# Kernel tuning notes

Measured on AMD Instinct MI355X. Metric: run time of the kernel, lower is better.

The kernel has to match this reference:

```python
import functools
import jax
import jax.numpy as jnp
from jax import lax

D_MODEL = 1024
BATCH = 2
SEQ = 8192
DEPTH = 1
DEC_BATCH = 128
DEC_SEQ = 1
PAST_LEN = 8192
PAGE_SIZE = 128

D_RNN = 1280
RNN_BLOCKS = 16
RNN_BLOCK = D_RNN // RNN_BLOCKS
CONV_W = 4
LRU_C = 8.0
N_HEADS = 16
QK_NOPE = 64
QK_ROPE = 32
V_HEAD = 64
Q_LORA = 384
KV_LORA = 256
ROPE_THETA = 10000.0
SM_SCALE = (QK_NOPE + QK_ROPE) ** -0.5
Q_BLOCK = 128
D_FF = 2816
D_PLE = 256
EPS = 1e-6
O_XR = D_RNN
O_YR = O_XR + D_RNN
O_Q = O_YR + Q_LORA
O_KV = O_Q + KV_LORA
O_KR = O_KV + QK_ROPE
O_GA = O_KR + D_MODEL
D_IN = O_GA + D_MODEL


def rmsnorm(x, g):
    xf = x.astype(jnp.float32)
    y = xf * lax.rsqrt(jnp.mean(xf * xf, axis=-1, keepdims=True) + EPS)
    return (y * g.astype(jnp.float32)).astype(x.dtype)


def swiglu(u, w_gate, w_up, w_down):
    return (jax.nn.silu(u @ w_gate) * (u @ w_up)) @ w_down


def rope(x, pos):
    half = QK_ROPE // 2
    freqs = ROPE_THETA ** (-jnp.arange(half, dtype=jnp.float32) / half)
    ang = pos.astype(jnp.float32)[:, None] * freqs[None, :]
    cos = jnp.cos(ang)[:, None, :]
    sin = jnp.sin(ang)[:, None, :]
    xf = x.astype(jnp.float32)
    x1, x2 = xf[..., :half], xf[..., half:]
    return jnp.concatenate([x1 * cos - x2 * sin, x1 * sin + x2 * cos], axis=-1).astype(x.dtype)


def causal_conv(x, buf, w, b):
    s = x.shape[1]
    xe = jnp.concatenate([buf.astype(x.dtype), x], axis=1)
    y = b + xe[:, 0:s] * w[0]
    for k in range(1, CONV_W):
        y = y + xe[:, k:k + s] * w[k]
    return y, xe[:, -(CONV_W - 1):]


def rg_lru(x, h0, w_a, b_a, w_i, b_i, lam):
    bsz, s, _ = x.shape
    xb = x.reshape(bsz, s, RNN_BLOCKS, RNN_BLOCK)
    r = jax.nn.sigmoid(jnp.einsum('bsnc,ncd->bsnd', xb, w_a) + b_a).reshape(bsz, s, D_RNN)
    gi = jax.nn.sigmoid(jnp.einsum('bsnc,ncd->bsnd', xb, w_i) + b_i).reshape(bsz, s, D_RNN)
    log_a = -LRU_C * r.astype(jnp.float32) * jax.nn.softplus(-lam.astype(jnp.float32))
    a = jnp.exp(log_a)
    mult = jnp.sqrt(-jnp.expm1(2.0 * log_a))
    bt = mult * (gi * x).astype(jnp.float32)
    bt = bt.at[:, 0].add(a[:, 0] * h0.astype(jnp.float32))

    def combine(left, right):
        a1, b1 = left
        a2, b2 = right
        return a1 * a2, a2 * b1 + b2

    _, h = lax.associative_scan(combine, (a, bt), axis=1)
    return h.astype(x.dtype), h[:, -1].astype(h0.dtype)


def mla_project(cq_in, kv_in, kr_in, pos, q_norm, w_uq, w_qr, kv_norm, w_uk):
    cq = rmsnorm(cq_in, q_norm)
    q_nope = jnp.einsum('bsr,rhd->bshd', cq, w_uq)
    q_rope = rope(jnp.einsum('bsr,rhd->bshd', cq, w_qr), pos)
    ckv = rmsnorm(kv_in, kv_norm)
    k_rope = rope(kr_in[:, :, None, :], pos)[:, :, 0]
    q_abs = jnp.einsum('bshd,rhd->bshr', q_nope, w_uk)
    return q_abs, q_rope, ckv, k_rope


def mla_scores(q_abs, q_rope, ckv, krope):
    s = jnp.einsum('bqhr,bkr->bhqk', q_abs, ckv) + jnp.einsum('bqhd,bkd->bhqk', q_rope, krope)
    return s.astype(jnp.float32) * SM_SCALE


def mla_attend_prompt(q_abs, q_rope, ckv, krope):
    bsz, s = q_abs.shape[0], q_abs.shape[1]
    nb = s // Q_BLOCK
    qa = q_abs.reshape(bsz, nb, Q_BLOCK, N_HEADS, KV_LORA).transpose(1, 0, 2, 3, 4)
    qr = q_rope.reshape(bsz, nb, Q_BLOCK, N_HEADS, QK_ROPE).transpose(1, 0, 2, 3, 4)
    kpos = jnp.arange(s)

    def block(args):
        qa_b, qr_b, start = args
        sc = mla_scores(qa_b, qr_b, ckv, krope)
        qpos = start + jnp.arange(Q_BLOCK)
        sc = jnp.where(kpos[None, :] <= qpos[:, None], sc, -jnp.inf)
        p = jax.nn.softmax(sc, axis=-1).astype(ckv.dtype)
        return jnp.einsum('bhqk,bkr->bqhr', p, ckv)

    o = lax.map(block, (qa, qr, jnp.arange(nb) * Q_BLOCK))
    return o.transpose(1, 0, 2, 3, 4).reshape(bsz, s, N_HEADS, KV_LORA)


def mla_attend_sample(q_abs, q_rope, ckv_new, kr_new, ckv_pool, kr_pool, page_table):
    bd, q = q_abs.shape[0], q_abs.shape[1]
    ckv_past = ckv_pool[page_table].reshape(bd, -1, KV_LORA).astype(ckv_new.dtype)
    kr_past = kr_pool[page_table].reshape(bd, -1, QK_ROPE).astype(kr_new.dtype)
    s_past = mla_scores(q_abs, q_rope, ckv_past, kr_past)
    s_new = mla_scores(q_abs, q_rope, ckv_new, kr_new)
    s_new = jnp.where(jnp.tril(jnp.ones((q, q), dtype=bool)), s_new, -jnp.inf)
    n_past = s_past.shape[-1]
    p = jax.nn.softmax(jnp.concatenate([s_past, s_new], axis=-1), axis=-1).astype(ckv_new.dtype)
    return (jnp.einsum('bhqk,bkr->bqhr', p[..., :n_past], ckv_past)
            + jnp.einsum('bhqk,bkr->bqhr', p[..., n_past:], ckv_new))


def decoder_layer(x, p, pos, h0, conv_buf, attend, lw):
    u = rmsnorm(x, lw['ffn1_pre'])
    x = x + 0.5 * rmsnorm(swiglu(u, lw['ffn1_w_gate'], lw['ffn1_w_up'], lw['ffn1_w_down']), lw['ffn1_post'])
    u = rmsnorm(x, lw['mix_pre'])
    z = u @ lw['w_in']
    xr, yr, cq_in, kv_in, kr_in = z[..., :O_XR], z[..., O_XR:O_YR], z[..., O_YR:O_Q], z[..., O_Q:O_KV], z[..., O_KV:O_KR]
    g_a, g_b = z[..., O_KR:O_GA], z[..., O_GA:D_IN]
    xc, conv_new = causal_conv(xr, conv_buf, lw['conv_w'], lw['conv_b'])
    hseq, h_last = rg_lru(xc, h0, lw['lru_w_a'], lw['lru_b_a'], lw['lru_w_i'], lw['lru_b_i'], lw['lru_lambda'])
    y_a = (hseq * jax.nn.gelu(yr)) @ lw['w_branch_rnn']
    q_abs, q_rope, ckv, krope = mla_project(cq_in, kv_in, kr_in, pos, lw['q_norm'], lw['w_uq'], lw['w_qr'], lw['kv_norm'], lw['w_uk'])
    o_lat = attend(q_abs, q_rope, ckv, krope)
    o = jnp.einsum('bshr,rhv->bshv', o_lat, lw['w_uv'])
    y_b = o.reshape(o.shape[0], o.shape[1], N_HEADS * V_HEAD) @ lw['w_branch_attn']
    m = jax.nn.sigmoid(g_a) * y_a + jax.nn.sigmoid(g_b) * y_b
    x = x + rmsnorm(m @ lw['w_out'], lw['mix_post'])
    u = rmsnorm(x, lw['ffn2_pre'])
    x = x + 0.5 * rmsnorm(swiglu(u, lw['ffn2_w_gate'], lw['ffn2_w_up'], lw['ffn2_w_down']), lw['ffn2_post'])
    e = jax.nn.sigmoid(x @ lw['ple_gate']) * (p @ lw['ple_proj'])
    x = x + rmsnorm(e, lw['ple_post'])
    return x, (ckv, krope, h_last, conv_new)


def setup_inputs(seed: int = 0) -> dict:
    key = jax.random.key(seed)
    ks = list(jax.random.split(key, 64))
    f32 = jnp.float32

    def nrm(shape, scale):
        return jax.random.normal(ks.pop(), shape, f32) * scale

    def gain(n):
        return 1.0 + nrm((DEPTH, n), 0.05)

    n_pages = PAST_LEN // PAGE_SIZE
    n_used = DEC_BATCH * n_pages
    n_pool = (n_used * 5) // 4
    page_table = jax.random.permutation(ks.pop(), n_pool)[:n_used].reshape(DEC_BATCH, n_pages).astype(jnp.int32)
    a0 = jax.random.uniform(ks.pop(), (DEPTH, D_RNN), f32, 0.9, 0.999)
    lru_lambda = jnp.log(a0) - jnp.log1p(-a0)
    return {
        'x_prompt': nrm((BATCH, SEQ, D_MODEL), 1.0),
        'x_sample': nrm((DEC_BATCH, DEC_SEQ, D_MODEL), 1.0),
        'p_prompt': nrm((DEPTH, BATCH, SEQ, D_PLE), 1.0),
        'p_sample': nrm((DEPTH, DEC_BATCH, DEC_SEQ, D_PLE), 1.0),
        'cache_ckv': nrm((DEPTH, n_pool, PAGE_SIZE, KV_LORA), 1.0),
        'cache_krope': nrm((DEPTH, n_pool, PAGE_SIZE, QK_ROPE), 1.0),
        'state_h': nrm((DEPTH, DEC_BATCH, D_RNN), 0.5),
        'state_conv': nrm((DEPTH, DEC_BATCH, CONV_W - 1, D_RNN), 1.0),
        'page_table': page_table,
        'ffn1_pre': gain(D_MODEL),
        'ffn1_w_gate': nrm((DEPTH, D_MODEL, D_FF), D_MODEL ** -0.5),
        'ffn1_w_up': nrm((DEPTH, D_MODEL, D_FF), D_MODEL ** -0.5),
        'ffn1_w_down': nrm((DEPTH, D_FF, D_MODEL), D_FF ** -0.5),
        'ffn1_post': gain(D_MODEL),
        'mix_pre': gain(D_MODEL),
        'w_in': nrm((DEPTH, D_MODEL, D_IN), D_MODEL ** -0.5),
        'conv_w': nrm((DEPTH, CONV_W, D_RNN), CONV_W ** -0.5),
        'conv_b': nrm((DEPTH, D_RNN), 0.02),
        'lru_w_a': nrm((DEPTH, RNN_BLOCKS, RNN_BLOCK, RNN_BLOCK), RNN_BLOCK ** -0.5),
        'lru_b_a': nrm((DEPTH, RNN_BLOCKS, RNN_BLOCK), 0.02),
        'lru_w_i': nrm((DEPTH, RNN_BLOCKS, RNN_BLOCK, RNN_BLOCK), RNN_BLOCK ** -0.5),
        'lru_b_i': nrm((DEPTH, RNN_BLOCKS, RNN_BLOCK), 0.02),
        'lru_lambda': lru_lambda,
        'w_branch_rnn': nrm((DEPTH, D_RNN, D_MODEL), D_RNN ** -0.5),
        'q_norm': gain(Q_LORA),
        'w_uq': nrm((DEPTH, Q_LORA, N_HEADS, QK_NOPE), Q_LORA ** -0.5),
        'w_qr': nrm((DEPTH, Q_LORA, N_HEADS, QK_ROPE), Q_LORA ** -0.5),
        'kv_norm': gain(KV_LORA),
        'w_uk': nrm((DEPTH, KV_LORA, N_HEADS, QK_NOPE), KV_LORA ** -0.5),
        'w_uv': nrm((DEPTH, KV_LORA, N_HEADS, V_HEAD), KV_LORA ** -0.5),
        'w_branch_attn': nrm((DEPTH, N_HEADS * V_HEAD, D_MODEL), (N_HEADS * V_HEAD) ** -0.5),
        'w_out': nrm((DEPTH, D_MODEL, D_MODEL), D_MODEL ** -0.5),
        'mix_post': gain(D_MODEL),
        'ffn2_pre': gain(D_MODEL),
        'ffn2_w_gate': nrm((DEPTH, D_MODEL, D_FF), D_MODEL ** -0.5),
        'ffn2_w_up': nrm((DEPTH, D_MODEL, D_FF), D_MODEL ** -0.5),
        'ffn2_w_down': nrm((DEPTH, D_FF, D_MODEL), D_FF ** -0.5),
        'ffn2_post': gain(D_MODEL),
        'ple_gate': nrm((DEPTH, D_MODEL, D_MODEL), D_MODEL ** -0.5),
        'ple_proj': nrm((DEPTH, D_PLE, D_MODEL), D_PLE ** -0.5),
        'ple_post': gain(D_MODEL),
    }


def reference(x_prompt, x_sample, p_prompt, p_sample, cache_ckv, cache_krope, state_h, state_conv, page_table,
              ffn1_pre, ffn1_w_gate, ffn1_w_up, ffn1_w_down, ffn1_post,
              mix_pre, w_in, conv_w, conv_b, lru_w_a, lru_b_a, lru_w_i, lru_b_i, lru_lambda, w_branch_rnn,
              q_norm, w_uq, w_qr, kv_norm, w_uk, w_uv, w_branch_attn, w_out, mix_post,
              ffn2_pre, ffn2_w_gate, ffn2_w_up, ffn2_w_down, ffn2_post,
              ple_gate, ple_proj, ple_post):
    bsz = x_prompt.shape[0]
    pos_prompt = jnp.arange(x_prompt.shape[1], dtype=jnp.int32)
# ... rest of the reference not shown
```

## Files before the change

### kernel.hip

```cpp
#include <hip/hip_runtime.h>
#include <cstdio>
#include <cstdint>

#define GAS __attribute__((address_space(1)))
#define LAS __attribute__((address_space(3)))
typedef unsigned short bf16;
typedef short bf16x8 __attribute__((ext_vector_type(8)));
typedef short s16x4 __attribute__((ext_vector_type(4)));
typedef float f32x2 __attribute__((ext_vector_type(2)));
typedef float f32x4 __attribute__((ext_vector_type(4)));
typedef float f32x16 __attribute__((ext_vector_type(16)));
typedef unsigned u32x2 __attribute__((ext_vector_type(2)));
typedef unsigned u32x4 __attribute__((ext_vector_type(4)));
typedef __bf16 bf16x2_t __attribute__((ext_vector_type(2)));

constexpr int DM = 1024, SEQ = 8192, NBATCH = 2, MP = NBATCH * SEQ, NS = 128, MT = 16640, NMT = MT / 256;
constexpr int DFF = 2816, DRNN = 1280, NBLK = 16, BLK = 80, QL = 384, KVL = 256, ROPE = 32, NH = 16;
constexpr int DPLE = 256, DIN = 5280, ZW = 5376;
constexpr int Z_XR = 0, Z_YR = 1280, Z_CQ = 2560, Z_KV = 2944, Z_KR = 3200, Z_GA = 3328, Z_GB = 4352;
constexpr int QW = 1536, KVW = 2048;
constexpr int PAGE = 128, NPAGES = 64;
constexpr float EPS = 1e-6f;
constexpr float C2 = 0.10206207261596577f * 1.4426950408889634f;
constexpr size_t O_Y = 0, O_CKV_P = 16908288, O_KR_P = 21102592, O_H_P = 21626880, O_CONV_P = 21629440, O_CKV_S = 21637120, O_KR_S = 21669888, O_H_S = 21673984, O_CONV_S = 21837824, O_END = 22329344;
// ... 145 lines not shown
            while ((unsigned)__builtin_amdgcn_readfirstlane(__hip_atomic_load(c0, __ATOMIC_RELAXED, __HIP_MEMORY_SCOPE_AGENT)) < 32u) { __builtin_amdgcn_s_sleep(1); if (++sp > (1u << 20)) break; }
            __builtin_amdgcn_fence(__ATOMIC_ACQUIRE, "agent"); }
        asm volatile("s_waitcnt vmcnt(0) lgkmcnt(0)" ::: "memory"); __builtin_amdgcn_s_barrier(); asm volatile("" ::: "memory");
        if (lane < 32) { float t = 0.f;
#pragma unroll
            for (int k = 0; k < 4; ++k) t += __hip_atomic_load(slot + k, __ATOMIC_RELAXED, __HIP_MEMORY_SCOPE_AGENT);
            S[row] = c / sqrtf(t * (1.f / 1024.f) + 1e-6f); }
        asm volatile("s_waitcnt vmcnt(0) lgkmcnt(0)" ::: "memory"); __builtin_amdgcn_s_barrier(); asm volatile("" ::: "memory");
    }
    __device__ __forceinline__ void fused(f32x4 (&acc)[2][2][4][2], const Unit& u, int wr, int wc, int fr, int fq, LAS unsigned char* lds, int wid, int lane) const {
        const LAS float* S = (const LAS float*)(lds + 4096);
        if constexpr (PRE == 1) {
#pragma unroll
            for (int bj = 0; bj < 2; ++bj)
#pragma unroll
                for (int ai = 0; ai < 2; ++ai)
#pragma unroll
                    for (int m = 0; m < 4; ++m) { const size_t off = (size_t)(u.pm * BM + ai * HALF + wr * 64 + m * 16 + fr) * 1024 + u.pn * BM + bj * HALF + wc * 32 + 8 * fq;
                        const u32x4 zq = *(const u32x4*)(aux + off); f32x4 v0 = acc[ai][bj][m][0], v1 = acc[ai][bj][m][1];
#pragma unroll
                        for (int j = 0; j < 4; ++j) { v0[j] = sigmoid_f(v0[j]); v1[j] = sigmoid_f(v1[j]); }
                        acc[ai][bj][m][0] = v0 * (f32x4){bflo(zq.x), bfhi(zq.x), bflo(zq.y), bfhi(zq.y)}; acc[ai][bj][m][1] = v1 * (f32x4){bflo(zq.z), bfhi(zq.z), bflo(zq.w), bfhi(zq.w)}; }
        }
        u32x4 xres[1][2][4];
        if constexpr (SRC != 0) {
#pragma unroll
            for (int bj = 0; bj < 1; ++bj)
#pragma unroll
                for (int ai = 0; ai < 2; ++ai)
#pragma unroll
                    for (int m = 0; m < 4; ++m) xres[bj][ai][m] = *(const u32x4*)((SRC == 1 ? XR : XN) + (size_t)(u.pm * BM + ai * HALF + wr * 64 + m * 16 + fr) * 1024 + u.pn * BM + bj * HALF + wc * 32 + 8 * fq);
        }
        stats(acc, u, wr, wc, fr, fq, lds, wid, lane, 0, coef);
#pragma unroll
        for (int bj = 0; bj < 2; ++bj) {
            const int col = u.pn * BM + bj * HALF + wc * 32 + 8 * fq;
            const f32x4 g0 = *(const f32x4*)(gpost + col), g1 = *(const f32x4*)(gpost + col + 4);
#pragma unroll
            for (int ai = 0; ai < 2; ++ai)
#pragma unroll
                for (int m = 0; m < 4; ++m) {
                    const int rl = ai * HALF + wr * 64 + m * 16 + fr; const size_t off = (size_t)(u.pm * BM + rl) * 1024 + col; const float r = S[rl];
                    f32x4 x0, x1;
                    if constexpr (SRC == 0) { x0 = *(const f32x4*)(xin + off); x1 = *(const f32x4*)(xin + off + 4); }
                    else { const u32x4 w = bj == 0 ? xres[0][ai][m] : *(const u32x4*)((SRC == 1 ? XR : XN) + off); x0 = (f32x4){bflo(w.x), bfhi(w.x), bflo(w.y), bfhi(w.y)}; x1 = (f32x4){bflo(w.z), bfhi(w.z), bflo(w.w), bfhi(w.w)}; }
                    x0 = x0 + acc[ai][bj][m][0] * g0 * r; x1 = x1 + acc[ai][bj][m][1] * g1 * r;
                    acc[ai][bj][m][0] = x0; acc[ai][bj][m][1] = x1;
                    if constexpr (NEXT == 0) { *(f32x4*)(Y + off) = x0; *(f32x4*)(Y + off + 4) = x1; }
                    else { u32x4 w; w.x = pk2(x0[0], x0[1]); w.y = pk2(x0[2], x0[3]); w.z = pk2(x1[0], x1[1]); w.w = pk2(x1[2], x1[3]); *(u32x4*)((NEXT == 1 ? XR : XN) + off) = w; }
                }
        }
        if constexpr (NEXT == 1) {
            stats(acc, u, wr, wc, fr, fq, lds, wid, lane, 1, 1.f);
#pragma unroll
            for (int bj = 0; bj < 2; ++bj) {
                const int col = u.pn * BM + bj * HALF + wc * 32 + 8 * fq;
                const f32x4 g0 = *(const f32x4*)(gpre + col), g1 = *(const f32x4*)(gpre + col + 4);
#pragma unroll
                for (int ai = 0; ai < 2; ++ai)
#pragma unroll
                    for (int m = 0; m < 4; ++m) {
                        const int rl = ai * HALF + wr * 64 + m * 16 + fr; const size_t off = (size_t)(u.pm * BM + rl) * 1024 + col; const float r = S[rl];
                        const f32x4 x0 = acc[ai][bj][m][0] * g0 * r, x1 = acc[ai][bj][m][1] * g1 * r;
                        u32x4 w; w.x = pk2(x0[0], x0[1]); w.y = pk2(x0[2], x0[3]); w.z = pk2(x1[0], x1[1]); w.w = pk2(x1[2], x1[3]); *(u32x4*)(XN + off) = w;
                    }
            }
        }
    }
};
template <class EpiT, class Sched, bool ALIGN_EPI = false, bool SP2 = false>
__device__ __forceinline__ void gemm_phase(LAS unsigned char* lds, const Gemm g, const Sched& S, const EpiT& E, int wv) {
    int tid_ = TIDW(wv); asm volatile("" : "+v"(tid_));
    const int tid = tid_, wid = __builtin_amdgcn_readfirstlane(tid >> 6), lane = tid & 63, wr = wid >> 2, wc = wid & 3, fr = lane & 15, fq = lane >> 4;
    const int K = g.K, nt = K / BK;
    unsigned voffA[2], voffB[2];
#pragma unroll
    for (int i = 0; i < 2; ++i) { int R, C; stage_rc(tid * 16 + i * 8192, R, C); const int Rb = EpiT::PERM ? ((R & ~31) + perm32(R & 31)) : R;
        voffA[i] = (unsigned)(R * K + C) * 2u; voffB[i] = (unsigned)(Rb * K + C) * 2u; }
    const size_t kstep = (size_t)(BK * 2);
    const size_t hstep = (size_t)HALF * K * 2;
    const size_t tstep = 2 * hstep;
    const unsigned ldsw = (unsigned)wid * 1024u;
    const int aoff = lds_byte(wr * 64 + fr, fq * 8), boff = lds_byte(wc * 32 + fr, fq * 8);
#define PG8_SA(b, h) (((b) * 2 + (h)) * HTB)
#define PG8_SB(b, h) ((4 + (b) * 2 + (h)) * HTB)
#define PG8_STAGE(bufoff, gbase, voff) do { _Pragma("unroll") for (int _i = 0; _i < 2; ++_i) \
        __builtin_amdgcn_global_load_lds((const unsigned*)((const char*)(gbase) + (voff)[_i]), (LAS unsigned*)(lds + (bufoff) + ldsw + _i * 8192), 16, 0, 0); } while (0)
#define PG8_LDA(dst, b, h) do { _Pragma("unroll") for (int m = 0; m < 4; ++m) _Pragma("unroll") for (int k = 0; k < 2; ++k) dst[m][k] = *(const LAS bf16x8*)(lds + PG8_SA(b, h) + aoff + m * 2048 + k * 1024); } while (0)
#define PG8_LDB(dst, b, h) do { _Pragma("unroll") for (int n = 0; n < 2; ++n) _Pragma("unroll") for (int k = 0; k < 2; ++k) dst[n][k] = *(const LAS bf16x8*)(lds + PG8_SB(b, h) + boff + n * 2048 + k * 1024); } while (0)
#define PG8_MMA(ai, bj, At, Bt) do { __builtin_amdgcn_s_setprio(1); _Pragma("unroll") for (int m = 0; m < 4; ++m) _Pragma("unroll") for (int n = 0; n < 2; ++n) _Pragma("unroll") for (int k = 0; k < 2; ++k) \
        acc[ai][bj][m][n] = __builtin_amdgcn_mfma_f32_16x16x32_bf16(Bt[n][k], At[m][k], acc[ai][bj][m][n], 0, 0, 0); __builtin_amdgcn_s_setprio(0); } while (0)
#define PG8_WAIT_V(n) asm volatile("s_waitcnt vmcnt(" #n ")" ::: "memory")
#define PG8_WAIT_L(n) asm volatile("s_waitcnt lgkmcnt(" #n ")" ::: "memory")
#define PG8_BAR __builtin_amdgcn_s_barrier()
#define PG8_SCHED __builtin_amdgcn_sched_barrier(0)
    Unit cur, nxt; int ui = 0;
    if (!S.next(0, cur)) return;
    f32x4 acc[2][2][4][2];
#pragma unroll
    for (int a = 0; a < 2; ++a)
#pragma unroll
        for (int b = 0; b < 2; ++b)
#pragma unroll
            for (int m = 0; m < 4; ++m)
#pragma unroll
                for (int n = 0; n < 2; ++n) acc[a][b][m][n] = (f32x4){0.f, 0.f, 0.f, 0.f};
    bf16x8 At[4][2], B0[2][2], B1[2][2];
    const char* cA = (const char*)g.A + (size_t)cur.pm * tstep; const char* cB = (const char*)g.Bt + (size_t)cur.pn * tstep;
    S.a_ready(cur);
    if constexpr (SP2) {
        PG8_STAGE(PG8_SB(0, 0), cB, voffB); PG8_STAGE(PG8_SB(0, 1), cB + hstep, voffB); PG8_STAGE(PG8_SA(0, 0), cA, voffA); PG8_STAGE(PG8_SA(0, 1), cA + hstep, voffA);
        if (wr == 1) PG8_BAR;
        PG8_WAIT_V(2); PG8_BAR;
        PG8_STAGE(PG8_SB(1, 0), cB + kstep, voffB); PG8_STAGE(PG8_SA(1, 0), cA + kstep, voffA); PG8_STAGE(PG8_SB(1, 1), cB + hstep + kstep, voffB);
        PG8_WAIT_V(6); PG8_BAR;
    } else {
        PG8_STAGE(PG8_SB(0, 0), cB, voffB); PG8_STAGE(PG8_SA(0, 0), cA, voffA); PG8_STAGE(PG8_SB(0, 1), cB + hstep, voffB); PG8_STAGE(PG8_SA(0, 1), cA + hstep, voffA);
        if (wr == 1) PG8_BAR;
        PG8_WAIT_V(4); PG8_BAR;
        PG8_STAGE(PG8_SB(1, 0), cB + kstep, voffB); PG8_STAGE(PG8_SA(1, 0), cA + kstep, voffA); PG8_STAGE(PG8_SB(1, 1), cB + hstep + kstep, voffB);
        PG8_WAIT_V(6); PG8_BAR;
    }
    for (;;) {
        const bool has_next = S.next(ui + 1, nxt);
        const char* nA = has_next ? (const char*)g.A + (size_t)nxt.pm * tstep : cA; const char* nB = has_next ? (const char*)g.Bt + (size_t)nxt.pn * tstep : cB;
        for (int t = 0; t < nt; t += 2) {
            const bool last = (t == nt - 2);
            const char* a1 = cA + (size_t)(t + 1) * kstep;
            const char* a2 = last ? nA : cA + (size_t)(t + 2) * kstep; const char* b2 = last ? nB : cB + (size_t)(t + 2) * kstep;
            const char* a3 = a2 + kstep; const char* b3 = b2 + kstep;
            if (last && has_next) S.a_ready(nxt);
            if constexpr (SP2) {
            PG8_LDB(B0, 0, 0); PG8_LDB(B1, 0, 1); PG8_SCHED; PG8_LDA(At, 0, 0); PG8_STAGE(PG8_SA(1, 1), a1 + hstep, voffA);
            PG8_WAIT_V(8); PG8_WAIT_L(0); PG8_BAR; PG8_MMA(0, 0, At, B0); PG8_MMA(0, 1, At, B1); PG8_BAR; PG8_SCHED;
// ... 519 lines not shown
    int lane_ = lane_id(); asm volatile("" : "+v"(lane_)); const int lane = lane_, l15 = lane & 15;
    unsigned char* ws = (unsigned char*)a.in[I_WS + z];
    const int n = u & 15, ch0 = n * BLK, cidx = 8 * (u >> 4) + wave;
    __syncthreads();
    { const u32x4* src = (const u32x4*)(ws + WS_LW + (size_t)n * 33280); LAS u32x4* dst = (LAS u32x4*)(lds + L2_LW);
      for (int i = TIDW(wave); i < 2080; i += 512) dst[i] = src[i]; }
    { const int tid = TIDW(wave); if (tid < 480) { const int t = tid / 96, c = tid - 96 * t; float v = 0.f;
        if (c < 80) v = t < 4 ? ((const float*)a.in[I_CONVW + z])[t * DRNN + ch0 + c] : ((const float*)a.in[I_CONVB + z])[ch0 + c];
        ((LAS float*)(lds + L2_CW))[tid] = v; } }
    float gba[5], gbi[5], gsp[5], carry[5], aprod[5];
#pragma unroll
    for (int ct = 0; ct < 5; ++ct) { const int cg = ch0 + ct * 16 + l15; gba[ct] = ((const float*)a.in[I_LBA + z])[cg]; gbi[ct] = ((const float*)a.in[I_LBI + z])[cg];
        gsp[ct] = log1pf(expf(-((const float*)a.in[I_LAM + z])[cg])); carry[ct] = 0.f; aprod[ct] = 1.f; }
    const bf16* Zp = (const bf16*)(ws + WS_Z);
    const int row_c = cidx * 128, tib_c = (cidx & 63) * 128, g4 = lane >> 4;
    u32x4 zwA[3][5], zwB[3][5];
    lru_load<PASS>(Zp, ch0, row_c, tib_c, l15, g4, zwA);
    if (PASS == 2) {
        const f32x2* SUM = (const f32x2*)(ws + WS_SUM);
        const int nprev = cidx & 63, base = cidx & ~63, qn = (nprev + 3) >> 2, lo = base + g4 * qn, hi = (lo + qn < base + nprev) ? lo + qn : base + nprev;
        float fa[5], fh[5];
#pragma unroll
        for (int ct = 0; ct < 5; ++ct) { fa[ct] = 1.f; fh[ct] = 0.f; }
        for (int jc = lo; jc < hi; jc += 8) {
            f32x2 sm[8][5];
#pragma unroll
            for (int k = 0; k < 8; ++k)
#pragma unroll
                for (int ct = 0; ct < 5; ++ct) sm[k][ct] = (jc + k < hi) ? SUM[(size_t)(jc + k) * DRNN + ch0 + ct * 16 + l15] : (f32x2){1.f, 0.f};
#pragma unroll
            for (int k = 0; k < 8; ++k)
#pragma unroll
                for (int ct = 0; ct < 5; ++ct) { fh[ct] = sm[k][ct].x * fh[ct] + sm[k][ct].y; fa[ct] = sm[k][ct].x * fa[ct]; }
        }
#pragma unroll
        for (int ct = 0; ct < 5; ++ct) { float c = 0.f;
            float Aq[4], Hq[4]; row4(fa[ct], Aq); row4(fh[ct], Hq);
#pragma unroll
            for (int gq = 0; gq < 4; ++gq) c = Aq[gq] * c + Hq[gq];
            carry[ct] = c; }
    }
    __syncthreads();
#pragma unroll 1
    for (int mt = 0; mt < 8; mt += 2) {
        lru_load<PASS>(Zp, ch0, row_c + 16 * (mt + 1), tib_c + 16 * (mt + 1), l15, g4, zwB);
        lru_tile<PASS, false>(a, z, ws, lds, n, row_c + 16 * mt, tib_c + 16 * mt, lane, wave, gba, gbi, gsp, carry, aprod, zwA);
        if (mt + 2 < 8) lru_load<PASS>(Zp, ch0, row_c + 16 * (mt + 2), tib_c + 16 * (mt + 2), l15, g4, zwA);
        lru_tile<PASS, false>(a, z, ws, lds, n, row_c + 16 * (mt + 1), tib_c + 16 * (mt + 1), lane, wave, gba, gbi, gsp, carry, aprod, zwB);
    }
    if (PASS == 1) { if (lane < 16) { for (int ct = 0; ct < 5; ++ct) ((f32x2*)(ws + WS_SUM))[(size_t)cidx * DRNN + ch0 + ct * 16 + l15] = (f32x2){aprod[ct], carry[ct]}; } }
    else {
        float* out = (float*)a.in[I_OUT + z];
        if ((cidx & 63) == 63) {
            const int bb = cidx >> 6;
// ... 493 lines not shown
    const int lo = args.ph_lo, hi = args.ph_hi;
#define IN(k) (lo <= (k) && (k) < hi)
#define PH_BEGIN int z = 0; asm volatile("" : "+s"(z)); int tid = TIDW(wv0); asm volatile("" : "+v"(tid)); const int lane = tid & 63, wave = wv0; \
    const int G = gridDim.x; const int bx = blockIdx.x; const int vcu = (G % 8 == 0) ? (bx % 8) * (G / 8) + bx / 8 : bx; unsigned char* ws = (unsigned char*)args.in[I_WS + z]; \
    LAS unsigned char* ring = lds + RING_OFF; (void)lane; (void)wave; (void)vcu; (void)ws; (void)ring; (void)tid;
#define SEAM(k) do { if (IN(k) && IN((k) + 1)) { int zb = 0; asm volatile("" : "+s"(zb)); XcdBarrier bar; bar.bar = (unsigned*)((unsigned char*)args.in[I_WS + zb] + WS_CTL) + CW_BAR; bar.x = xb_xcc_id(); \
        bar.st = (volatile LAS unsigned*)(lds + MISC_OFF) + 8; bar.t0 = (TIDW(wv0) == 0); xcd_barrier(bar); } } while (0)
    typedef pg8::StaticOrder SO;
#define GBAR() do { int zb = 0; asm volatile("" : "+s"(zb)); XcdBarrier bar; bar.bar = (unsigned*)((unsigned char*)args.in[I_WS + zb] + WS_CTL) + CW_BAR; bar.x = xb_xcc_id(); \
        bar.st = (volatile LAS unsigned*)(lds + MISC_OFF) + 8; bar.t0 = (TIDW(wv0) == 0); xcd_barrier(bar); } while (0)
#define BAR_ARRIVE() do { int zb = 0; asm volatile("" : "+s"(zb)); XcdBarrier bar; bar.bar = (unsigned*)((unsigned char*)args.in[I_WS + zb] + WS_CTL) + CW_BAR; bar.x = xb_xcc_id(); \
        bar.st = (volatile LAS unsigned*)(lds + MISC_OFF) + 8; bar.t0 = (TIDW(wv0) == 0); xcd_barrier_arrive(bar); } while (0)
#define BAR_FINISH() do { int zb = 0; asm volatile("" : "+s"(zb)); XcdBarrier bar; bar.bar = (unsigned*)((unsigned char*)args.in[I_WS + zb] + WS_CTL) + CW_BAR; bar.x = xb_xcc_id(); \
        bar.st = (volatile LAS unsigned*)(lds + MISC_OFF) + 8; bar.t0 = (TIDW(wv0) == 0); xcd_barrier_finish(bar); } while (0)
#define PHASE(k, ...) if (IN(k)) { { constexpr int rep = 0; (void)rep; __VA_ARGS__ } if constexpr (((REPEAT_MASK) >> (k)) & 1) { GBAR(); { constexpr int rep = 1; (void)rep; __VA_ARGS__ } } }

    PHASE(0, { PH_BEGIN p0_prologue(args, lds, vcu, G, tid, lane, wave); })
    SEAM(0);
    PHASE(1, { PH_BEGIN pg8::Gemm g{(const bf16*)(ws + WS_XN), (const bf16*)(ws + WS_BUP1), MT, 2 * DFF, DM}; SO S; S.init(MT, 2 * DFF, G, bx);
        pg8::Epi<pg8::EM_SWIGLU> E{(bf16*)(ws + WS_H), DFF, nullptr, 0, nullptr, 0, 1.f};
        pg8::gemm_phase<pg8::Epi<pg8::EM_SWIGLU>, SO, true, true>(ring, g, S, E, wv0);
        if (rep == 0) convert_in_tail(args, lds, S.nwg, G, bx, CV_A, CV_B, wv0); })
    SEAM(1);
    PHASE(2, { PH_BEGIN sgemm_sample<pg8::EM_PLAIN, DFF>(lds, (const bf16*)(ws + WS_H), (const bf16*)(ws + WS_BDN1), DM, (bf16*)(ws + WS_F), DM, nullptr, 0, nullptr, 0, vcu, G, wv0, (unsigned*)(ws + WS_CTL) + CW_SN + 0 * 8 * 64);
        pg8::Gemm g{(const bf16*)(ws + WS_H), (const bf16*)(ws + WS_BDN1), MP, DM, DFF}; SO S; S.init(MP, DM, G, bx);
        pg8::EpiNorm<1, 0> E{(const float*)args.in[I_XP + z], (bf16*)(ws + WS_XR), (bf16*)(ws + WS_XN), nullptr, (const float*)args.in[I_F1POST + z], (const float*)args.in[I_MIXPRE + z], 0.5f, (float*)(ws + WS_NSLOT) + (size_t)0 * 2 * 64 * 256 * 4, (unsigned*)(ws + WS_CTL) + CW_PN + 0 * 2 * 64 * 64, nullptr};
        pg8::gemm_phase<pg8::EpiNorm<1, 0>, SO, true, true>(ring, g, S, E, wv0);
        sample_norm<1, 0>(args, (unsigned*)(ws + WS_CTL) + CW_SN + 0 * 8 * 64, (const bf16*)(ws + WS_F), 0.5f, I_F1POST, I_MIXPRE, G, vcu, wv0); })
    SEAM(3);
    PHASE(4, { PH_BEGIN pg8::Gemm g{(const bf16*)(ws + WS_XN), (const bf16*)(ws + WS_BIN), MT, ZW, DM}; SO S; S.init(MT, ZW, G, bx);
        pg8::Epi<pg8::EM_WIN> E{(bf16*)(ws + WS_Z), ZW, nullptr, 0, nullptr, 0, 1.f};
        pg8::gemm_phase<pg8::Epi<pg8::EM_WIN>, SO, true, true>(ring, g, S, E, wv0);
        if (rep == 0) convert_in_tail(args, lds, S.nwg, G, bx, CV_B, CV_N, wv0); })
    SEAM(4);
    PHASE(5, { PH_BEGIN
        for (int u = vcu; u < 256; u += G) lru_cu_unit<1>(args, lds, u, wv0);
        mla_prep(args, vcu, G, lane, wave);
    })
    SEAM(5);
    PHASE(6, {
        { PH_BEGIN for (int u = vcu; u < 256; u += G) lru_cu_unit<2>(args, lds, u, wv0); }
        __syncthreads();
        { PH_BEGIN sgemm_sample<pg8::EM_PLAIN, QL>(lds, (const bf16*)(ws + WS_CQ), (const bf16*)(ws + WS_BQ), QW, (bf16*)(ws + WS_Q), QW, nullptr, 0, nullptr, 0, vcu, G, wv0);
          sgemm_sample<pg8::EM_PLAIN, DPLE>(lds, (const bf16*)(ws + WS_PB), (const bf16*)(ws + WS_BPP), DM, (bf16*)(ws + WS_PPB), DM, nullptr, 0, nullptr, 0, vcu, G, wv0); }
    })
    SEAM(6);
    PHASE(7, {
        bool dec7;
        { PH_BEGIN const int nq = (G % 8 == 0) ? 8 : 1, q = (nq == 8) ? (bx & 7) : 0, ci = (nq == 8) ? (bx >> 3) : bx, cpq = G / nq, ndq = (NDEC / nq < cpq) ? NDEC / nq : cpq;
          const bool early = EARLY_DEC && (G == 256); dec7 = early && ci < ndq;
// ... 41 lines not shown
                do {
                    const int kc = cur < ya0 ? cur : cur - ny, bh = hq * q + 2 * (kc >> 6) + (kc & 1), qb = 31 - ((kc & 63) >> 1);
                    more = nxt < nitem && !(nxt >= ya0 && nxt < ya0 + ny);
                    const int kn = more ? (nxt < ya0 ? nxt : nxt - ny) : 0, bhn = hq * q + 2 * (kn >> 6) + (kn & 1), qbn = 31 - ((kn & 63) >> 1);
                    pattn4::block<0>((const bf16*)(ws + WS_Q), (const bf16*)(ws + WS_KVB), (const bf16*)(ws + WS_KR), (const float*)(ws + WS_ROPE), (bf16*)(ws + WS_OB), lds, bh >> 4, bh & 15, qb, 0, wv0,
                                     primed, more, bhn >> 4, bhn & 15, qbn, qr);
                    primed = true; cur = nxt; if (cur < nitem) nxt = q_grab(que, slot, wv0);
                } while (more);
            }
        }
        __syncthreads();
#if ATT_SHADOW >= 0
        GBAR();
        { int z2 = 0; asm volatile("" : "+s"(z2)); unsigned char* ws2 = (unsigned char*)args.in[I_WS + z2];
          const int G2 = gridDim.x, bx2 = blockIdx.x, vcu2 = (G2 % 8 == 0) ? (bx2 % 8) * (G2 / 8) + bx2 / 8 : bx2;
          bf16x8 qrs[6];
          for (int L = vcu2; L < 512; L += G2) { const int bh = L >> 4, x = L & 15;
            pattn4::block<ATT_SHADOW>((const bf16*)(ws2 + WS_Q), (const bf16*)(ws2 + WS_KVB), (const bf16*)(ws2 + WS_KR), (const float*)(ws2 + WS_ROPE), (bf16*)(ws2 + WS_END), lds, bh >> 4, bh & 15, x, 0, wv0, false, false, 0, 0, 0, qrs);
            pattn4::block<ATT_SHADOW>((const bf16*)(ws2 + WS_Q), (const bf16*)(ws2 + WS_KVB), (const bf16*)(ws2 + WS_KR), (const float*)(ws2 + WS_ROPE), (bf16*)(ws2 + WS_END), lds, bh >> 4, bh & 15, 31 - x, 0, wv0, false, false, 0, 0, 0, qrs); } }
        __syncthreads();
#endif
    })
    SEAM(8);
    PHASE(9, { PH_BEGIN sgemm_sample<pg8::EM_FMAZ, DM>(lds, (const bf16*)(ws + WS_OB), (const bf16*)(ws + WS_BATT), DM, (bf16*)(ws + WS_MX), DM, (const bf16*)(ws + WS_Z) + Z_GB, ZW, (const bf16*)(ws + WS_YAG), DM, vcu, G, wv0);
        pg8::Gemm g{(const bf16*)(ws + WS_OB), (const bf16*)(ws + WS_BATT), MP, DM, DM}; SO S; S.init(MP, DM, G, bx);
        pg8::Epi<pg8::EM_FMAZ> E{(bf16*)(ws + WS_MX), DM, (const bf16*)(ws + WS_Z) + Z_GB, ZW, (const bf16*)(ws + WS_YAG), DM, 1.f};
        pg8::gemm_phase<pg8::Epi<pg8::EM_FMAZ>, SO, true, true>(ring, g, S, E, wv0); })
    SEAM(9);
    PHASE(10, { PH_BEGIN sgemm_sample<pg8::EM_PLAIN, DM>(lds, (const bf16*)(ws + WS_MX), (const bf16*)(ws + WS_BOUT), DM, (bf16*)(ws + WS_F), DM, nullptr, 0, nullptr, 0, vcu, G, wv0, (unsigned*)(ws + WS_CTL) + CW_SN + 1 * 8 * 64);
        pg8::Gemm g{(const bf16*)(ws + WS_MX), (const bf16*)(ws + WS_BOUT), MP, DM, DM}; SO S; S.init(MP, DM, G, bx);
        pg8::EpiNorm<1, 1> E{nullptr, (bf16*)(ws + WS_XR), (bf16*)(ws + WS_XN), nullptr, (const float*)args.in[I_MIXPOST + z], (const float*)args.in[I_F2PRE + z], 1.0f, (float*)(ws + WS_NSLOT) + (size_t)1 * 2 * 64 * 256 * 4, (unsigned*)(ws + WS_CTL) + CW_PN + 1 * 2 * 64 * 64, nullptr};
        pg8::gemm_phase<pg8::EpiNorm<1, 1>, SO, true, true>(ring, g, S, E, wv0);
        sample_norm<1, 1>(args, (unsigned*)(ws + WS_CTL) + CW_SN + 1 * 8 * 64, (const bf16*)(ws + WS_F), 1.0f, I_MIXPOST, I_F2PRE, G, vcu, wv0); })
    SEAM(11);
    PHASE(12, { PH_BEGIN pg8::Gemm g{(const bf16*)(ws + WS_XN), (const bf16*)(ws + WS_BUP2), MT, 2 * DFF, DM}; SO S; S.init(MT, 2 * DFF, G, bx);
        pg8::Epi<pg8::EM_SWIGLU> E{(bf16*)(ws + WS_H), DFF, nullptr, 0, nullptr, 0, 1.f};
        pg8::gemm_phase<pg8::Epi<pg8::EM_SWIGLU>, SO, true, true>(ring, g, S, E, wv0); }
        { PH_BEGIN const int nwg0 = (MT / 256) * (2 * DFF / 256), full = (nwg0 + G - 1) / G, nl = full * G - nwg0;
          if (nl == 0 || bx >= G - nl) { pg8::Gemm g2{(const bf16*)(ws + WS_PB), (const bf16*)(ws + WS_BPP), MP, DM, DPLE}; SO T; T.init(MP, DM, nl == 0 ? G : nl, nl == 0 ? bx : bx - (G - nl));
            pg8::Epi<pg8::EM_PLAIN> E2{(bf16*)(ws + WS_PPB), DM, nullptr, 0, nullptr, 0, 1.f};
            pg8::gemm_phase<pg8::Epi<pg8::EM_PLAIN>, SO, true, true>(ring, g2, T, E2, wv0); } } )
    SEAM(12);
    PHASE(13, { PH_BEGIN sgemm_sample<pg8::EM_PLAIN, DFF>(lds, (const bf16*)(ws + WS_H), (const bf16*)(ws + WS_BDN2), DM, (bf16*)(ws + WS_F), DM, nullptr, 0, nullptr, 0, vcu, G, wv0, (unsigned*)(ws + WS_CTL) + CW_SN + 2 * 8 * 64);
        pg8::Gemm g{(const bf16*)(ws + WS_H), (const bf16*)(ws + WS_BDN2), MP, DM, DFF}; SO S; S.init(MP, DM, G, bx);
        pg8::EpiNorm<2, 1> E{nullptr, (bf16*)(ws + WS_XR), (bf16*)(ws + WS_XN), nullptr, (const float*)args.in[I_F2POST + z], nullptr, 0.5f, (float*)(ws + WS_NSLOT) + (size_t)2 * 2 * 64 * 256 * 4, (unsigned*)(ws + WS_CTL) + CW_PN + 2 * 2 * 64 * 64, nullptr};
        pg8::gemm_phase<pg8::EpiNorm<2, 1>, SO, true, true>(ring, g, S, E, wv0);
        sample_norm<2, 1>(args, (unsigned*)(ws + WS_CTL) + CW_SN + 2 * 8 * 64, (const bf16*)(ws + WS_F), 0.5f, I_F2POST, I_F2POST, G, vcu, wv0); })
    SEAM(14);
    PHASE(15, { PH_BEGIN sgemm_sample<pg8::EM_SIGMUL, DM>(lds, (const bf16*)(ws + WS_XN), (const bf16*)(ws + WS_BPG), DM, (bf16*)(ws + WS_F), DM, (const bf16*)(ws + WS_PPB), DM, nullptr, 0, vcu, G, wv0, (unsigned*)(ws + WS_CTL) + CW_SN + 3 * 8 * 64);
        pg8::Gemm g{(const bf16*)(ws + WS_XN), (const bf16*)(ws + WS_BPG), MP, DM, DM}; SO S; S.init(MP, DM, G, bx);
        pg8::EpiNorm<0, 2, 1> E{nullptr, nullptr, (bf16*)(ws + WS_XN), (float*)args.in[I_OUT + z] + O_Y, (const float*)args.in[I_PPOST + z], nullptr, 1.0f, (float*)(ws + WS_NSLOT) + (size_t)3 * 2 * 64 * 256 * 4, (unsigned*)(ws + WS_CTL) + CW_PN + 3 * 2 * 64 * 64, (const bf16*)(ws + WS_PPB)};
        pg8::gemm_phase<pg8::EpiNorm<0, 2, 1>, SO, true, true>(ring, g, S, E, wv0);
        sample_norm<0, 2>(args, (unsigned*)(ws + WS_CTL) + CW_SN + 3 * 8 * 64, (const bf16*)(ws + WS_F), 1.0f, I_PPOST, I_PPOST, G, vcu, wv0); })
#undef IN
#undef SEAM
#undef PHASE
#undef GBAR
#undef PH_BEGIN
}

extern "C" void kernel_launch(void* const* d_in, const int* in_sizes, int n_in, void* d_out, int out_size, void* d_ws, size_t ws_size, hipStream_t stream) {
    static int grid = 0;
    if (grid == 0) {
        if (n_in != N_IN || (size_t)out_size != O_END || ws_size < WS_END) { fprintf(stderr, "kernel_launch: unexpected shapes (n_in %d, out %d, ws %zu)\n", n_in, out_size, ws_size); grid = -1; return; }
        int dev = 0, cus = 0, per_cu = 0;
        if (hipGetDevice(&dev) != hipSuccess || hipDeviceGetAttribute(&cus, hipDeviceAttributeMultiprocessorCount, dev) != hipSuccess) { grid = -1; return; }
        if (hipFuncSetAttribute((const void*)hybrid_fwd, hipFuncAttributeMaxDynamicSharedMemorySize, LDS_BYTES) != hipSuccess) { fprintf(stderr, "kernel_launch: hipFuncSetAttribute failed\n"); grid = -1; return; }
        if (hipOccupancyMaxActiveBlocksPerMultiprocessor(&per_cu, (const void*)hybrid_fwd, NWAVES * 64, LDS_BYTES) != hipSuccess || per_cu < 1) { fprintf(stderr, "kernel_launch: occupancy query says %d\n", per_cu); }
        (void)hipGetLastError();
        grid = cus;
    }
    if (grid < 0) return;
    (void)hipMemsetAsync((char*)d_ws + WS_CTL, 0, CTL_ZERO_BYTES, stream);
    Args a{};
    for (int i = 0; i < N_IN; ++i) a.in[i] = d_in[i];
// ... 11 lines not shown
```

Baseline: 1.719 ms.

## Overlap sample-path GEMMs with prompt GEMM prologue loads; trim register pressure

The small decode-batch GEMMs (sgemm_sample) move from before the prompt GEMM phase into a hook that runs right after the first global-to-LDS stage loads are issued. They now use a separate LDS region, so their work can hide the prompt GEMM's initial load latency. The residual prefetch in the norm epilogue is dropped and the scan combine loop is unrolled 4 instead of 8, both to reduce register pressure. This risks LDS conflicts between the sample GEMM and the staging ring, and adds a delay before the first barrier.

```diff
diff --git a/kernel.hip b/kernel.hip
--- a/kernel.hip
+++ b/kernel.hip
@@ -191,15 +191,6 @@
                         for (int j = 0; j < 4; ++j) { v0[j] = sigmoid_f(v0[j]); v1[j] = sigmoid_f(v1[j]); }
                         acc[ai][bj][m][0] = v0 * (f32x4){bflo(zq.x), bfhi(zq.x), bflo(zq.y), bfhi(zq.y)}; acc[ai][bj][m][1] = v1 * (f32x4){bflo(zq.z), bfhi(zq.z), bflo(zq.w), bfhi(zq.w)}; }
         }
-        u32x4 xres[1][2][4];
-        if constexpr (SRC != 0) {
-#pragma unroll
-            for (int bj = 0; bj < 1; ++bj)
-#pragma unroll
-                for (int ai = 0; ai < 2; ++ai)
-#pragma unroll
-                    for (int m = 0; m < 4; ++m) xres[bj][ai][m] = *(const u32x4*)((SRC == 1 ? XR : XN) + (size_t)(u.pm * BM + ai * HALF + wr * 64 + m * 16 + fr) * 1024 + u.pn * BM + bj * HALF + wc * 32 + 8 * fq);
-        }
         stats(acc, u, wr, wc, fr, fq, lds, wid, lane, 0, coef);
 #pragma unroll
         for (int bj = 0; bj < 2; ++bj) {
@@ -212,7 +203,7 @@
                     const int rl = ai * HALF + wr * 64 + m * 16 + fr; const size_t off = (size_t)(u.pm * BM + rl) * 1024 + col; const float r = S[rl];
                     f32x4 x0, x1;
                     if constexpr (SRC == 0) { x0 = *(const f32x4*)(xin + off); x1 = *(const f32x4*)(xin + off + 4); }
-                    else { const u32x4 w = bj == 0 ? xres[0][ai][m] : *(const u32x4*)((SRC == 1 ? XR : XN) + off); x0 = (f32x4){bflo(w.x), bfhi(w.x), bflo(w.y), bfhi(w.y)}; x1 = (f32x4){bflo(w.z), bfhi(w.z), bflo(w.w), bfhi(w.w)}; }
+                    else { const u32x4 w = *(const u32x4*)((SRC == 1 ? XR : XN) + off); x0 = (f32x4){bflo(w.x), bfhi(w.x), bflo(w.y), bfhi(w.y)}; x1 = (f32x4){bflo(w.z), bfhi(w.z), bflo(w.w), bfhi(w.w)}; }
                     x0 = x0 + acc[ai][bj][m][0] * g0 * r; x1 = x1 + acc[ai][bj][m][1] * g1 * r;
                     acc[ai][bj][m][0] = x0; acc[ai][bj][m][1] = x1;
                     if constexpr (NEXT == 0) { *(f32x4*)(Y + off) = x0; *(f32x4*)(Y + off + 4) = x1; }
@@ -237,8 +228,9 @@
         }
     }
 };
-template <class EpiT, class Sched, bool ALIGN_EPI = false, bool SP2 = false>
-__device__ __forceinline__ void gemm_phase(LAS unsigned char* lds, const Gemm g, const Sched& S, const EpiT& E, int wv) {
+struct NoPre { __device__ __forceinline__ void operator()() const {} };
+template <class EpiT, class Sched, bool ALIGN_EPI = false, bool SP2 = false, class Pre = NoPre>
+__device__ __forceinline__ void gemm_phase(LAS unsigned char* lds, const Gemm g, const Sched& S, const EpiT& E, int wv, const Pre& pre = Pre()) {
     int tid_ = TIDW(wv); asm volatile("" : "+v"(tid_));
     const int tid = tid_, wid = __builtin_amdgcn_readfirstlane(tid >> 6), lane = tid & 63, wr = wid >> 2, wc = wid & 3, fr = lane & 15, fq = lane >> 4;
     const int K = g.K, nt = K / BK;
@@ -279,6 +271,7 @@
     S.a_ready(cur);
     if constexpr (SP2) {
         PG8_STAGE(PG8_SB(0, 0), cB, voffB); PG8_STAGE(PG8_SB(0, 1), cB + hstep, voffB); PG8_STAGE(PG8_SA(0, 0), cA, voffA); PG8_STAGE(PG8_SA(0, 1), cA + hstep, voffA);
+        pre();
         if (wr == 1) PG8_BAR;
         PG8_WAIT_V(2); PG8_BAR;
         PG8_STAGE(PG8_SB(1, 0), cB + kstep, voffB); PG8_STAGE(PG8_SA(1, 0), cA + kstep, voffA); PG8_STAGE(PG8_SB(1, 1), cB + hstep + kstep, voffB);
@@ -844,14 +837,14 @@
         float fa[5], fh[5];
 #pragma unroll
         for (int ct = 0; ct < 5; ++ct) { fa[ct] = 1.f; fh[ct] = 0.f; }
-        for (int jc = lo; jc < hi; jc += 8) {
-            f32x2 sm[8][5];
-#pragma unroll
-            for (int k = 0; k < 8; ++k)
+        for (int jc = lo; jc < hi; jc += 4) {
+            f32x2 sm[4][5];
+#pragma unroll
+            for (int k = 0; k < 4; ++k)
 #pragma unroll
                 for (int ct = 0; ct < 5; ++ct) sm[k][ct] = (jc + k < hi) ? SUM[(size_t)(jc + k) * DRNN + ch0 + ct * 16 + l15] : (f32x2){1.f, 0.f};
 #pragma unroll
-            for (int k = 0; k < 8; ++k)
+            for (int k = 0; k < 4; ++k)
 #pragma unroll
                 for (int ct = 0; ct < 5; ++ct) { fh[ct] = sm[k][ct].x * fh[ct] + sm[k][ct].y; fa[ct] = sm[k][ct].x * fa[ct]; }
         }
@@ -1391,10 +1384,11 @@
         pg8::gemm_phase<pg8::Epi<pg8::EM_SWIGLU>, SO, true, true>(ring, g, S, E, wv0);
         if (rep == 0) convert_in_tail(args, lds, S.nwg, G, bx, CV_A, CV_B, wv0); })
     SEAM(1);
-    PHASE(2, { PH_BEGIN sgemm_sample<pg8::EM_PLAIN, DFF>(lds, (const bf16*)(ws + WS_H), (const bf16*)(ws + WS_BDN1), DM, (bf16*)(ws + WS_F), DM, nullptr, 0, nullptr, 0, vcu, G, wv0, (unsigned*)(ws + WS_CTL) + CW_SN + 0 * 8 * 64);
+    PHASE(2, { PH_BEGIN
+        auto pre = [&]() { sgemm_sample<pg8::EM_PLAIN, DFF>(lds + 32768, (const bf16*)(ws + WS_H), (const bf16*)(ws + WS_BDN1), DM, (bf16*)(ws + WS_F), DM, nullptr, 0, nullptr, 0, vcu, G, wv0, (unsigned*)(ws + WS_CTL) + CW_SN + 0 * 8 * 64); };
         pg8::Gemm g{(const bf16*)(ws + WS_H), (const bf16*)(ws + WS_BDN1), MP, DM, DFF}; SO S; S.init(MP, DM, G, bx);
         pg8::EpiNorm<1, 0> E{(const float*)args.in[I_XP + z], (bf16*)(ws + WS_XR), (bf16*)(ws + WS_XN), nullptr, (const float*)args.in[I_F1POST + z], (const float*)args.in[I_MIXPRE + z], 0.5f, (float*)(ws + WS_NSLOT) + (size_t)0 * 2 * 64 * 256 * 4, (unsigned*)(ws + WS_CTL) + CW_PN + 0 * 2 * 64 * 64, nullptr};
-        pg8::gemm_phase<pg8::EpiNorm<1, 0>, SO, true, true>(ring, g, S, E, wv0);
+        pg8::gemm_phase<pg8::EpiNorm<1, 0>, SO, true, true, decltype(pre)>(ring, g, S, E, wv0, pre);
         sample_norm<1, 0>(args, (unsigned*)(ws + WS_CTL) + CW_SN + 0 * 8 * 64, (const bf16*)(ws + WS_F), 0.5f, I_F1POST, I_MIXPRE, G, vcu, wv0); })
     SEAM(3);
     PHASE(4, { PH_BEGIN pg8::Gemm g{(const bf16*)(ws + WS_XN), (const bf16*)(ws + WS_BIN), MT, ZW, DM}; SO S; S.init(MT, ZW, G, bx);
@@ -1482,15 +1476,17 @@
 #endif
     })
     SEAM(8);
-    PHASE(9, { PH_BEGIN sgemm_sample<pg8::EM_FMAZ, DM>(lds, (const bf16*)(ws + WS_OB), (const bf16*)(ws + WS_BATT), DM, (bf16*)(ws + WS_MX), DM, (const bf16*)(ws + WS_Z) + Z_GB, ZW, (const bf16*)(ws + WS_YAG), DM, vcu, G, wv0);
+    PHASE(9, { PH_BEGIN
+        auto pre = [&]() { sgemm_sample<pg8::EM_FMAZ, DM>(lds + 32768, (const bf16*)(ws + WS_OB), (const bf16*)(ws + WS_BATT), DM, (bf16*)(ws + WS_MX), DM, (const bf16*)(ws + WS_Z) + Z_GB, ZW, (const bf16*)(ws + WS_YAG), DM, vcu, G, wv0); };
         pg8::Gemm g{(const bf16*)(ws + WS_OB), (const bf16*)(ws + WS_BATT), MP, DM, DM}; SO S; S.init(MP, DM, G, bx);
         pg8::Epi<pg8::EM_FMAZ> E{(bf16*)(ws + WS_MX), DM, (const bf16*)(ws + WS_Z) + Z_GB, ZW, (const bf16*)(ws + WS_YAG), DM, 1.f};
-        pg8::gemm_phase<pg8::Epi<pg8::EM_FMAZ>, SO, true, true>(ring, g, S, E, wv0); })
+        pg8::gemm_phase<pg8::Epi<pg8::EM_FMAZ>, SO, true, true, decltype(pre)>(ring, g, S, E, wv0, pre); })
     SEAM(9);
-    PHASE(10, { PH_BEGIN sgemm_sample<pg8::EM_PLAIN, DM>(lds, (const bf16*)(ws + WS_MX), (const bf16*)(ws + WS_BOUT), DM, (bf16*)(ws + WS_F), DM, nullptr, 0, nullptr, 0, vcu, G, wv0, (unsigned*)(ws + WS_CTL) + CW_SN + 1 * 8 * 64);
+    PHASE(10, { PH_BEGIN
+        auto pre = [&]() { sgemm_sample<pg8::EM_PLAIN, DM>(lds + 32768, (const bf16*)(ws + WS_MX), (const bf16*)(ws + WS_BOUT), DM, (bf16*)(ws + WS_F), DM, nullptr, 0, nullptr, 0, vcu, G, wv0, (unsigned*)(ws + WS_CTL) + CW_SN + 1 * 8 * 64); };
         pg8::Gemm g{(const bf16*)(ws + WS_MX), (const bf16*)(ws + WS_BOUT), MP, DM, DM}; SO S; S.init(MP, DM, G, bx);
         pg8::EpiNorm<1, 1> E{nullptr, (bf16*)(ws + WS_XR), (bf16*)(ws + WS_XN), nullptr, (const float*)args.in[I_MIXPOST + z], (const float*)args.in[I_F2PRE + z], 1.0f, (float*)(ws + WS_NSLOT) + (size_t)1 * 2 * 64 * 256 * 4, (unsigned*)(ws + WS_CTL) + CW_PN + 1 * 2 * 64 * 64, nullptr};
-        pg8::gemm_phase<pg8::EpiNorm<1, 1>, SO, true, true>(ring, g, S, E, wv0);
+        pg8::gemm_phase<pg8::EpiNorm<1, 1>, SO, true, true, decltype(pre)>(ring, g, S, E, wv0, pre);
         sample_norm<1, 1>(args, (unsigned*)(ws + WS_CTL) + CW_SN + 1 * 8 * 64, (const bf16*)(ws + WS_F), 1.0f, I_MIXPOST, I_F2PRE, G, vcu, wv0); })
     SEAM(11);
     PHASE(12, { PH_BEGIN pg8::Gemm g{(const bf16*)(ws + WS_XN), (const bf16*)(ws + WS_BUP2), MT, 2 * DFF, DM}; SO S; S.init(MT, 2 * DFF, G, bx);
@@ -1501,16 +1497,18 @@
             pg8::Epi<pg8::EM_PLAIN> E2{(bf16*)(ws + WS_PPB), DM, nullptr, 0, nullptr, 0, 1.f};
             pg8::gemm_phase<pg8::Epi<pg8::EM_PLAIN>, SO, true, true>(ring, g2, T, E2, wv0); } } )
     SEAM(12);
-    PHASE(13, { PH_BEGIN sgemm_sample<pg8::EM_PLAIN, DFF>(lds, (const bf16*)(ws + WS_H), (const bf16*)(ws + WS_BDN2), DM, (bf16*)(ws + WS_F), DM, nullptr, 0, nullptr, 0, vcu, G, wv0, (unsigned*)(ws + WS_CTL) + CW_SN + 2 * 8 * 64);
+    PHASE(13, { PH_BEGIN
+        auto pre = [&]() { sgemm_sample<pg8::EM_PLAIN, DFF>(lds + 32768, (const bf16*)(ws + WS_H), (const bf16*)(ws + WS_BDN2), DM, (bf16*)(ws + WS_F), DM, nullptr, 0, nullptr, 0, vcu, G, wv0, (unsigned*)(ws + WS_CTL) + CW_SN + 2 * 8 * 64); };
         pg8::Gemm g{(const bf16*)(ws + WS_H), (const bf16*)(ws + WS_BDN2), MP, DM, DFF}; SO S; S.init(MP, DM, G, bx);
         pg8::EpiNorm<2, 1> E{nullptr, (bf16*)(ws + WS_XR), (bf16*)(ws + WS_XN), nullptr, (const float*)args.in[I_F2POST + z], nullptr, 0.5f, (float*)(ws + WS_NSLOT) + (size_t)2 * 2 * 64 * 256 * 4, (unsigned*)(ws + WS_CTL) + CW_PN + 2 * 2 * 64 * 64, nullptr};
-        pg8::gemm_phase<pg8::EpiNorm<2, 1>, SO, true, true>(ring, g, S, E, wv0);
+        pg8::gemm_phase<pg8::EpiNorm<2, 1>, SO, true, true, decltype(pre)>(ring, g, S, E, wv0, pre);
         sample_norm<2, 1>(args, (unsigned*)(ws + WS_CTL) + CW_SN + 2 * 8 * 64, (const bf16*)(ws + WS_F), 0.5f, I_F2POST, I_F2POST, G, vcu, wv0); })
     SEAM(14);
-    PHASE(15, { PH_BEGIN sgemm_sample<pg8::EM_SIGMUL, DM>(lds, (const bf16*)(ws + WS_XN), (const bf16*)(ws + WS_BPG), DM, (bf16*)(ws + WS_F), DM, (const bf16*)(ws + WS_PPB), DM, nullptr, 0, vcu, G, wv0, (unsigned*)(ws + WS_CTL) + CW_SN + 3 * 8 * 64);
+    PHASE(15, { PH_BEGIN
+        auto pre = [&]() { sgemm_sample<pg8::EM_SIGMUL, DM>(lds + 32768, (const bf16*)(ws + WS_XN), (const bf16*)(ws + WS_BPG), DM, (bf16*)(ws + WS_F), DM, (const bf16*)(ws + WS_PPB), DM, nullptr, 0, vcu, G, wv0, (unsigned*)(ws + WS_CTL) + CW_SN + 3 * 8 * 64); };
         pg8::Gemm g{(const bf16*)(ws + WS_XN), (const bf16*)(ws + WS_BPG), MP, DM, DM}; SO S; S.init(MP, DM, G, bx);
         pg8::EpiNorm<0, 2, 1> E{nullptr, nullptr, (bf16*)(ws + WS_XN), (float*)args.in[I_OUT + z] + O_Y, (const float*)args.in[I_PPOST + z], nullptr, 1.0f, (float*)(ws + WS_NSLOT) + (size_t)3 * 2 * 64 * 256 * 4, (unsigned*)(ws + WS_CTL) + CW_PN + 3 * 2 * 64 * 64, (const bf16*)(ws + WS_PPB)};
-        pg8::gemm_phase<pg8::EpiNorm<0, 2, 1>, SO, true, true>(ring, g, S, E, wv0);
+        pg8::gemm_phase<pg8::EpiNorm<0, 2, 1>, SO, true, true, decltype(pre)>(ring, g, S, E, wv0, pre);
         sample_norm<0, 2>(args, (unsigned*)(ws + WS_CTL) + CW_SN + 3 * 8 * 64, (const bf16*)(ws + WS_F), 1.0f, I_PPOST, I_PPOST, G, vcu, wv0); })
 #undef IN
 #undef SEAM
```

Measured after the change: 1.710 ms, median of 2. No clear change (-0.5%).
